# Kernel optimization log

Hardware: AMD Instinct MI355X
Metric: run time of the kernel (lower is better)

The kernel has to match this reference:

```python
"""One inference step (DEPTH layers) of a hybrid decoder trunk: Griffin-style parallel gated merge of
a causal multi-scale pooling mixer (PoolFormer) and a multi-scale retention mixer (RetNet), each
widened with a SiLU gate path, wrapped in sandwich RMSNorm and adaLN shift/scale/gate conditioning.

Inputs:
  x_prompt  (BATCH, SEQ, D_MODEL)           new sequences, positions 0..SEQ-1
  x_sample  (DEC_BATCH, DEC_SEQ, D_MODEL)   new tokens at positions PAST_LEN..PAST_LEN+DEC_SEQ-1
  state_pool (DEPTH, DEC_BATCH, POOL_BUF, D_POOL)       last 15 pooling-branch input rows
  state_ret  (DEPTH, DEC_BATCH, N_HEADS, HEAD_DK, HEAD_DV) retention recurrent state
  c_prompt (BATCH, D_MODEL), c_sample (DEC_BATCH, D_MODEL)  conditioning vectors
  weights (leading DEPTH axis)
Returns tuple:
  (y_prompt (BATCH, SEQ, D_MODEL),
   y_sample (DEC_BATCH, DEC_SEQ, D_MODEL),
   new_state_pool_prompt (DEPTH, BATCH, POOL_BUF, D_POOL),
   new_state_ret_prompt  (DEPTH, BATCH, N_HEADS, HEAD_DK, HEAD_DV),
   new_state_pool_sample (DEPTH, DEC_BATCH, POOL_BUF, D_POOL),
   new_state_ret_sample  (DEPTH, DEC_BATCH, N_HEADS, HEAD_DK, HEAD_DV))
"""
import jax, jax.numpy as jnp
from jax import lax

D_MODEL = 2048
BATCH = 4
SEQ = 2048
DEPTH = 1
DEC_BATCH = 128
DEC_SEQ = 1
PAST_LEN = 16384

D_POOL = D_MODEL // 2
POOL_WINDOWS = (2, 4, 8, 16)
POOL_GROUPS = len(POOL_WINDOWS)
POOL_GROUP_DIM = D_POOL // POOL_GROUPS
POOL_BUF = max(POOL_WINDOWS) - 1
N_HEADS = 8
HEAD_DK = D_MODEL // 16
HEAD_DV = D_MODEL // 8
D_QK = N_HEADS * HEAD_DK
D_V = N_HEADS * HEAD_DV
CHUNK = 128
ROPE_BASE = 10000.0
EPS = 1e-6
D_IN = 2 * D_POOL + 2 * D_QK + 2 * D_V
SPLITS = (D_POOL, 2 * D_POOL, 2 * D_POOL + D_QK, 2 * D_POOL + 2 * D_QK, 2 * D_POOL + 2 * D_QK + D_V)


def rmsnorm(x, g):
    xf = x.astype(jnp.float32)
    xf = xf * lax.rsqrt(jnp.mean(xf * xf, axis=-1, keepdims=True) + EPS)
    return xf * g.astype(jnp.float32)


def rotary(x, start):
    T = x.shape[1]
    half = HEAD_DK // 2
    inv = ROPE_BASE ** (-jnp.arange(half, dtype=jnp.float32) / half)
    pos = start + jnp.arange(T, dtype=jnp.float32)
    ang = pos[:, None] * inv[None, :]
    cos = jnp.cos(ang)[None, :, None, :]
    sin = jnp.sin(ang)[None, :, None, :]
    x1, x2 = x[..., :half], x[..., half:]
    return jnp.concatenate([x1 * cos - x2 * sin, x1 * sin + x2 * cos], axis=-1)


def pool_mixer(xa, buf, start, pool_w, pool_scale):
    B, T, _ = xa.shape
    P = POOL_BUF
    ext = jnp.concatenate([buf.astype(jnp.float32), xa.astype(jnp.float32)], axis=1)
    cs = jnp.concatenate([jnp.zeros((B, 1, D_POOL), jnp.float32), jnp.cumsum(ext, axis=1)], axis=1)
    pos = start + jnp.arange(T)
    outs = []
    for g, w in enumerate(POOL_WINDOWS):
        sl = slice(g * POOL_GROUP_DIM, (g + 1) * POOL_GROUP_DIM)
        win = cs[:, P + 1:P + 1 + T, sl] - cs[:, P + 1 - w:P + 1 - w + T, sl]
        cnt = jnp.minimum(pos + 1, w).astype(jnp.float32)[None, :, None]
        outs.append(win / cnt - ext[:, P:, sl])
    pooled = jnp.stack(outs, axis=2)
    mixed = jnp.einsum('btgc,gcd->btgd', pooled, pool_w).reshape(B, T, D_POOL) * pool_scale
    return mixed, ext[:, -POOL_BUF:]


def retention(q, k, v, S0):
    B, H, T, _ = q.shape
    C = min(CHUNK, T)
    NC = T // C
    lg = jnp.log1p(-jnp.power(2.0, -5.0 - jnp.arange(N_HEADS, dtype=jnp.float32)))
    idx = jnp.arange(C, dtype=jnp.float32)
    diff = idx[:, None] - idx[None, :]
    dmask = jnp.where(diff[None] >= 0, jnp.exp(jnp.maximum(diff, 0.0)[None] * lg[:, None, None]), 0.0)
    q_dec = jnp.exp((idx + 1.0)[None, :] * lg[:, None])[..., None]
    k_dec = jnp.exp((C - 1.0 - idx)[None, :] * lg[:, None])[..., None]
    chunk_dec = jnp.exp(C * lg)[:, None, None]

    def to_chunks(a):
        return jnp.moveaxis(a.reshape(B, H, NC, C, a.shape[-1]), 2, 0)

    def step(S, inp):
        qc, kc, vc = inp
        scores = jnp.einsum('bhld,bhmd->bhlm', qc, kc) * dmask
        o = jnp.einsum('bhlm,bhmv->bhlv', scores, vc) + jnp.einsum('bhld,bhdv->bhlv', qc * q_dec, S)
        S = chunk_dec * S + jnp.einsum('bhld,bhlv->bhdv', kc * k_dec, vc)
        return S, o

    S, o = lax.scan(step, S0, (to_chunks(q), to_chunks(k), to_chunks(v)))
    o = jnp.moveaxis(o, 0, 2).reshape(B, H, T, HEAD_DV)
    return o, S


def mixer_layer(x, c, buf, S0, start, ada_w, ada_b, g_pre, g_post, w_in, pool_w, pool_scale,
                gn_g, w_a_proj, w_b_proj, w_merge, b_merge, w_out):
    B, T, _ = x.shape
    mod = jax.nn.silu(c.astype(jnp.float32)) @ ada_w + ada_b
    shift, scale, gate = jnp.split(mod, 3, axis=-1)
    h = rmsnorm(x, g_pre) * (1.0 + scale[:, None]) + shift[:, None]
    z = h @ w_in
    a_x, a_g, q, k, v, b_g = jnp.split(z, SPLITS, axis=-1)
    y_a, new_buf = pool_mixer(a_x, buf, start, pool_w, pool_scale)
    y_a = y_a * jax.nn.silu(a_g)
    q = rotary(q.reshape(B, T, N_HEADS, HEAD_DK), start)
    k = rotary(k.reshape(B, T, N_HEADS, HEAD_DK), start) * (HEAD_DK ** -0.5)
    v = v.reshape(B, T, N_HEADS, HEAD_DV)
    o, S = retention(q.transpose(0, 2, 1, 3), k.transpose(0, 2, 1, 3), v.transpose(0, 2, 1, 3),
                     S0.astype(jnp.float32))
    o = o.transpose(0, 2, 1, 3)
    mu = jnp.mean(o, axis=-1, keepdims=True)
    var = jnp.mean(jnp.square(o - mu), axis=-1, keepdims=True)
    o = (o - mu) * lax.rsqrt(var + EPS) * gn_g
    y_b = o.reshape(B, T, D_V) * jax.nn.silu(b_g)
    ya = y_a @ w_a_proj
    yb = y_b @ w_b_proj
    gates = jax.nn.sigmoid(h @ w_merge + b_merge)
    g_a, g_b = jnp.split(gates, 2, axis=-1)
    out = rmsnorm((g_a * ya + g_b * yb) @ w_out, g_post)
    y = x.astype(jnp.float32) + gate[:, None] * out
    return y.astype(x.dtype), new_buf.astype(buf.dtype), S.astype(S0.dtype)


def setup_inputs(seed: int = 0) -> dict:
    key = jax.random.key(seed)
    ks = jax.random.split(key, 20)
    f32 = jnp.float32
    nrm = lambda k, shape, s: jax.random.normal(k, shape, f32) * s
    D = D_MODEL
    return {
        'x_prompt': nrm(ks[0], (BATCH, SEQ, D), 1.0),
        'x_sample': nrm(ks[1], (DEC_BATCH, DEC_SEQ, D), 1.0),
        'state_pool': nrm(ks[2], (DEPTH, DEC_BATCH, POOL_BUF, D_POOL), 1.0),
        'state_ret': nrm(ks[3], (DEPTH, DEC_BATCH, N_HEADS, HEAD_DK, HEAD_DV), 0.5),
        'c_prompt': nrm(ks[4], (BATCH, D), 1.0),
        'c_sample': nrm(ks[5], (DEC_BATCH, D), 1.0),
        'ada_w': nrm(ks[6], (DEPTH, D, 3 * D), 0.5 * D ** -0.5),
        'ada_b': nrm(ks[7], (DEPTH, 3 * D), 0.02),
        'g_pre': 1.0 + nrm(ks[8], (DEPTH, D), 0.02),
        'g_post': 1.0 + nrm(ks[9], (DEPTH, D), 0.02),
        'w_in': nrm(ks[10], (DEPTH, D, D_IN), D ** -0.5),
        'pool_w': nrm(ks[11], (DEPTH, POOL_GROUPS, POOL_GROUP_DIM, POOL_GROUP_DIM), POOL_GROUP_DIM ** -0.5),
        'pool_scale': 1.0 + nrm(ks[12], (DEPTH, D_POOL), 0.02),
        'gn_g': 1.0 + nrm(ks[13], (DEPTH, N_HEADS, HEAD_DV), 0.02),
        'w_a_proj': nrm(ks[14], (DEPTH, D_POOL, D), D_POOL ** -0.5),
        'w_b_proj': nrm(ks[15], (DEPTH, D_V, D), D_V ** -0.5),
        'w_merge': nrm(ks[16], (DEPTH, D, 2 * D), D ** -0.5),
        'b_merge': nrm(ks[17], (DEPTH, 2 * D), 0.02),
        'w_out': nrm(ks[18], (DEPTH, D, D), D ** -0.5),
    }


def reference(x_prompt, x_sample, state_pool, state_ret, c_prompt, c_sample, ada_w, ada_b, g_pre, g_post,
              w_in, pool_w, pool_scale, gn_g, w_a_proj, w_b_proj, w_merge, b_merge, w_out):
    xp, xs = x_prompt, x_sample
    pool_p, ret_p, pool_s, ret_s = [], [], [], []
    for l in range(DEPTH):
        params = (ada_w[l], ada_b[l], g_pre[l], g_post[l], w_in[l], pool_w[l], pool_scale[l], gn_g[l],
                  w_a_proj[l], w_b_proj[l], w_merge[l], b_merge[l], w_out[l])
        buf0 = jnp.zeros((xp.shape[0], POOL_BUF, D_POOL), state_pool.dtype)
        S00 = jnp.zeros((xp.shape[0], N_HEADS, HEAD_DK, HEAD_DV), state_ret.dtype)
        xp, bp, sp = mixer_layer(xp, c_prompt, buf0, S00, 0, *params)
        xs, bs, ss = mixer_layer(xs, c_sample, state_pool[l], state_ret[l], PAST_LEN, *params)
        pool_p.append(bp)
        ret_p.append(sp)
        pool_s.append(bs)
        ret_s.append(ss)
    new_pool_prompt = jnp.stack(pool_p, axis=0)
    new_ret_prompt = jnp.stack(ret_p, axis=0)
    new_pool_sample = jnp.stack(pool_s, axis=0)
    new_ret_sample = jnp.stack(ret_s, axis=0)
    return (xp, xs, new_pool_prompt, new_ret_prompt, new_pool_sample, new_ret_sample)
```

## Files before the change

kernel.hip:

```cpp
#include <hip/hip_runtime.h>
#include <cstdio>
#include <cstdint>

#ifndef PH_MASK
#define PH_MASK 255
#endif
#ifndef MK_N_LAUNCHES
#define MK_N_LAUNCHES 1
#endif

namespace pg8 {
#define PG8_LAS __attribute__((address_space(3)))
typedef unsigned short bf16_t;
typedef short bf16x8 __attribute__((ext_vector_type(8)));
typedef float f32x4 __attribute__((ext_vector_type(4)));
typedef unsigned u32x4 __attribute__((ext_vector_type(4)));
typedef unsigned u32x2 __attribute__((ext_vector_type(2)));
constexpr int BM = 256, BK = 64, HALF = 128, HTB = HALF * BK * 2  , STAGE_BYTES = 8 * HTB, NXCD = 8, WGM = 8;

__host__ __device__ __forceinline__ int lds_byte(int r, int c) { const int st = (r >> 4) * 2 + (c >> 5), rr = r & 15, cc = c & 31, ob = rr * 64 + cc * 2; return st * 1024 + (ob ^ (((ob >> 9) & 1) << 5)); }
__host__ __device__ __forceinline__ void stage_rc(int b, int& R, int& C) { const int st = b / 1024, sb = b % 1024, swz = sb ^ (((sb >> 9) & 1) << 5); R = (st >> 1) * 16 + swz / 64; C = (st & 1) * 32 + (swz % 64) / 2; }
__host__ __device__ __forceinline__ int perm32(int rho) { const int n = rho >> 4, i = rho & 15; return 8 * (i >> 2) + 4 * n + (i & 3); }

struct Unit { int pm, pn; };
struct Gemm { const bf16_t* A; const bf16_t* Bt; int K, lda, ldb, a_pn_bytes; };

struct StaticOrder {
    int nM, nN, nwg, G, c;
    __host__ __device__ void init(int M, int N, int G_, int c_) { nM = M / BM; nN = N / BM; nwg = nM * nN; G = G_; c = c_; }
    __host__ __device__ bool next(int i, Unit& u) const {
        const long L = (long)i * G + c; if (L >= nwg) return false;
        int wgid = (int)L; { const int q = nwg / NXCD, r = nwg % NXCD, xcd = wgid % NXCD, off = wgid / NXCD; wgid = (xcd < r ? xcd * (q + 1) : r * (q + 1) + (xcd - r) * q) + off; }
        const int nig = WGM * nN, gid = wgid / nig, fm = gid * WGM, gsz = (nM - fm) < WGM ? (nM - fm) : WGM;
        u.pm = fm + ((wgid % nig) % gsz); u.pn = (wgid % nig) / gsz; return true;
    }
};

__device__ __forceinline__ unsigned cvt_pk_bf16(float lo, float hi) { unsigned r; asm volatile("v_cvt_pk_bf16_f32 %0, %1, %2" : "=v"(r) : "v"(lo), "v"(hi)); return r; }
// ... 526 lines not shown

__device__ __forceinline__ void h_row(Frame& F, const float* xrow, const float* modrow, bf16* orow) {
    const GAS f32x4* xr = (const GAS f32x4*)xrow + F.lane;
    f32x4 v[8]; float s = 0.f;
#pragma unroll
    for (int j = 0; j < 8; ++j) { v[j] = xr[64 * j]; s += (v[j].x * v[j].x + v[j].y * v[j].y) + (v[j].z * v[j].z + v[j].w * v[j].w); }
    const float rstd = 1.0f / sqrtf(wave_sum(s) * (1.0f / DM) + EPS);
    GAS v2u* o8 = (GAS v2u*)orow + F.lane;
#pragma unroll
    for (int j = 0; j < 8; ++j) {
        const int col = 4 * F.lane + 256 * j;
        const f32x4 g = *(const f32x4*)(F.g_pre + col), sh = *(const f32x4*)(modrow + col), sc = *(const f32x4*)(modrow + DM + col);
        const f32x4 o = v[j] * rstd * g * (sc + 1.0f) + sh;
        v2u w; w.x = pk2(o.x, o.y); w.y = pk2(o.z, o.w); o8[64 * j] = w;
    }
}

__device__ __forceinline__ unsigned off_a(unsigned row, unsigned ch) { return 2048u * (row >> 3) + 512u * (ch >> 2) + 64u * (row & 7) + 16u * ((ch & 3) ^ ((row >> 2) & 3)); }
struct RowA { unsigned e, d; };
struct TrA { unsigned t0, t1; };
__device__ __forceinline__ RowA row_addr(unsigned lane) { RowA r; r.e = off_a(lane & 31, lane >> 5); r.d = off_a(lane & 31, 2 + (lane >> 5)) - r.e; return r; }
__device__ __forceinline__ TrA tr_addr(unsigned lane) { const unsigned h = lane >> 5, blk = (lane >> 4) & 1, q = (lane & 15) >> 2, p = lane & 3; TrA t;
    t.t0 = off_a(8 * h + q, 2 * blk + (p >> 1)) + 8 * (p & 1); t.t1 = off_a(8 * h + 4 + q, 2 * blk + (p >> 1)) + 8 * (p & 1); return t; }
__device__ __forceinline__ bf16x8 frag_row(const LAS unsigned char* img, const RowA& ra, int s) { return *(const LAS bf16x8*)(img + (ra.e + (unsigned)(s & 1) * ra.d + 512u * (unsigned)(s >> 1))); }
__device__ __forceinline__ bf16x8 frag_tr(const LAS unsigned char* img, const TrA& ta, int c, int ks) {
    const s16x4 lo = __builtin_bit_cast(s16x4, __builtin_amdgcn_ds_read_tr16_b64_v4i16((LAS s16x4*)(img + ta.t0 + 512 * c + 4096 * ks)));
    const s16x4 hi = __builtin_bit_cast(s16x4, __builtin_amdgcn_ds_read_tr16_b64_v4i16((LAS s16x4*)(img + ta.t1 + 512 * c + 4096 * ks)));
    return __builtin_shufflevector(lo, hi, 0, 1, 2, 3, 4, 5, 6, 7);
}
#define MFMA32(a, b, c) __builtin_amdgcn_mfma_f32_32x32x16_bf16((a), (b), (c), 0, 0, 0)
__device__ __forceinline__ int crow(int reg, int h) { return (reg & 3) + 8 * (reg >> 2) + 4 * h; }

__device__ __forceinline__ void ret_ab_unit(Frame& F, int unit) {
    const int bh = unit >> 1, half = unit & 1, b = bh >> 3, h = bh & 7, lane = F.lane, wave = F.wave, hh = lane >> 5;
    const float lg = lg2gamma(h);
    const float cdec = __builtin_amdgcn_exp2f(128.0f * lg);
    const int ti = wave & 3, tj = (wave >> 2) * 2;
    const TrA ta = tr_addr(lane);
    f32x16 acc[2];
#pragma unroll
    for (int e = 0; e < 16; ++e) { acc[0][e] = 0.f; acc[1][e] = 0.f; }
    const bf16* Zb = F.Z + (size_t)(b * SEQ) * LDZ;
    v4u rk[4], rv[4];
#define AB_LOAD(c) do { _Pragma("unroll") for (int i = 0; i < 4; ++i) { const int n = F.tid + 512 * i, row = n >> 4, ch = n & 15; const bf16* rp = Zb + (size_t)((c) * 128 + row) * LDZ; \
        rk[i] = *(const GAS v4u*)(rp + ZC_K + h * DK + ch * 8); rv[i] = *(const GAS v4u*)(rp + ZC_V + h * DV + half * 128 + ch * 8); } } while (0)
#define AB_STORE(buf) do { _Pragma("unroll") for (int i = 0; i < 4; ++i) { const int n = F.tid + 512 * i, row = n >> 4, ch = n & 15; \
        const float d = __builtin_amdgcn_exp2f((float)(127 - row) * lg); v4u kk = rk[i]; \
        kk.x = pk2(bflo(kk.x) * d, bfhi(kk.x) * d); kk.y = pk2(bflo(kk.y) * d, bfhi(kk.y) * d); kk.z = pk2(bflo(kk.z) * d, bfhi(kk.z) * d); kk.w = pk2(bflo(kk.w) * d, bfhi(kk.w) * d); \
        const unsigned o = (unsigned)(buf) * 65536u + (unsigned)(row >> 5) * 8192u + off_a(row & 31, ch); \
        *(LAS v4u*)(F.lds + o) = kk; *(LAS v4u*)(F.lds + 32768u + o) = rv[i]; } } while (0)
    AB_LOAD(0); AB_STORE(0); __syncthreads();
#pragma unroll 1
    for (int c = 0; c < 16; ++c) {
        if (c + 1 < 16) AB_LOAD(c + 1);
        if (c > 0) {
            bf16* sn = F.SN + ((size_t)(bh * 16 + c) * 256) * 128;
#pragma unroll
            for (int t = 0; t < 2; ++t) { const int dv = half * 128 + 32 * (tj + t) + (lane & 31);
#pragma unroll
                for (int g = 0; g < 4; ++g) { v2u w; w.x = pk2(acc[t][4 * g], acc[t][4 * g + 1]); w.y = pk2(acc[t][4 * g + 2], acc[t][4 * g + 3]);
                    *(GAS v2u*)(sn + (size_t)dv * 128 + 32 * ti + 8 * g + 4 * hh) = w; } }
        }
#pragma unroll
        for (int e = 0; e < 16; ++e) { acc[0][e] *= cdec; acc[1][e] *= cdec; }
        const LAS unsigned char* kb = F.lds + (c & 1) * 65536; const LAS unsigned char* vb = kb + 32768;
#pragma unroll
        for (int kk = 0; kk < 8; ++kk) {
            const bf16x8 a = frag_tr(kb + (kk >> 1) * 8192, ta, ti, kk & 1);
            const bf16x8 b0 = frag_tr(vb + (kk >> 1) * 8192, ta, tj, kk & 1), b1 = frag_tr(vb + (kk >> 1) * 8192, ta, tj + 1, kk & 1);
            acc[0] = MFMA32(a, b0, acc[0]); acc[1] = MFMA32(a, b1, acc[1]);
        }
        if (c + 1 < 16) AB_STORE((c + 1) & 1);
        __syncthreads();
    }
#undef AB_LOAD
#undef AB_STORE
    float* so = F.out + O_RP + (size_t)bh * (DK * DV);
#pragma unroll
    for (int t = 0; t < 2; ++t) { const int dv = half * 128 + 32 * (tj + t) + (lane & 31);
#pragma unroll
        for (int e = 0; e < 16; ++e) so[(size_t)(32 * ti + crow(e, hh)) * DV + dv] = acc[t][e]; }
}

__device__ __forceinline__ void pooled_prompt(Frame& F) {
    const int gt = F.vcu * (NWAVES * 64) + F.tid, NGT = F.G * NWAVES * 64;
    for (int it = gt; it < MP * 128; it += NGT) {
        const int row = it >> 7, q = it & 127, t = row & (SEQ - 1), w = 2 << (q >> 5), cnt = (t + 1 < w) ? t + 1 : w;
        const bf16* p = F.Z + (size_t)row * LDZ + ZC_AX + q * 8;
        float s[8], a[8];
        { const v4u x = *(const GAS v4u*)p; a[0] = bflo(x.x); a[1] = bfhi(x.x); a[2] = bflo(x.y); a[3] = bfhi(x.y); a[4] = bflo(x.z); a[5] = bfhi(x.z); a[6] = bflo(x.w); a[7] = bfhi(x.w); }
#pragma unroll
        for (int e = 0; e < 8; ++e) s[e] = a[e];
        for (int j = 1; j < cnt; ++j) { const v4u x = *(const GAS v4u*)(p - (size_t)j * LDZ);
            s[0] += bflo(x.x); s[1] += bfhi(x.x); s[2] += bflo(x.y); s[3] += bfhi(x.y); s[4] += bflo(x.z); s[5] += bfhi(x.z); s[6] += bflo(x.w); s[7] += bfhi(x.w); }
        const float inv = 1.0f / (float)cnt;
        v4u o; o.x = pk2(s[0] * inv - a[0], s[1] * inv - a[1]); o.y = pk2(s[2] * inv - a[2], s[3] * inv - a[3]); o.z = pk2(s[4] * inv - a[4], s[5] * inv - a[5]); o.w = pk2(s[6] * inv - a[6], s[7] * inv - a[7]);
        *(GAS v4u*)(F.POOLED + (size_t)row * DPOOL + q * 8) = o;
    }
}
__device__ __forceinline__ void pooled_sample(Frame& F) {
    const int gt = F.vcu * (NWAVES * 64) + F.tid, NGT = F.G * NWAVES * 64;
    for (int it = gt; it < MS * 128; it += NGT) {
        const int bs = it >> 7, q = it & 127, w = 2 << (q >> 5);
        const v4u x = *(const GAS v4u*)(F.Z + (size_t)(MP + bs) * LDZ + ZC_AX + q * 8);
        float a[8] = {bflo(x.x), bfhi(x.x), bflo(x.y), bfhi(x.y), bflo(x.z), bfhi(x.z), bflo(x.w), bfhi(x.w)}, s[8];
#pragma unroll
        for (int e = 0; e < 8; ++e) s[e] = a[e];
        const float* sp = F.st_pool + (size_t)bs * 15 * DPOOL + q * 8;
        float* op = F.out + O_PS + (size_t)bs * 15 * DPOOL + q * 8;
#pragma unroll
        for (int i = 14; i >= 0; --i) {
            const f32x4 b0 = *(const f32x4*)(sp + (size_t)i * DPOOL), b1 = *(const f32x4*)(sp + (size_t)i * DPOOL + 4);
            if (i >= 1) { *(f32x4*)(op + (size_t)(i - 1) * DPOOL) = b0; *(f32x4*)(op + (size_t)(i - 1) * DPOOL + 4) = b1; }
            if (15 - i < w) { s[0] += b0.x; s[1] += b0.y; s[2] += b0.z; s[3] += b0.w; s[4] += b1.x; s[5] += b1.y; s[6] += b1.z; s[7] += b1.w; }
        }
        const float inv = 1.0f / (float)w;
        v4u o; o.x = pk2(s[0] * inv - a[0], s[1] * inv - a[1]); o.y = pk2(s[2] * inv - a[2], s[3] * inv - a[3]); o.z = pk2(s[4] * inv - a[4], s[5] * inv - a[5]); o.w = pk2(s[6] * inv - a[6], s[7] * inv - a[7]);
        *(GAS v4u*)(F.POOLED + (size_t)(MP + bs) * DPOOL + q * 8) = o;
    }
}
__device__ __forceinline__ void ret_sample_item(Frame& F, int item) {
    const int bs = item >> 3, h = item & 7, lane = F.lane, wave = F.wave, row = MP + bs;
    const float gam = 1.0f - __builtin_amdgcn_exp2f((float)(-5 - h));
    const bf16* zr = F.Z + (size_t)row * LDZ;
    f32x4 v4; { const v2u x = *(const GAS v2u*)(zr + ZC_V + h * DV + 4 * lane); v4 = (f32x4){bflo(x.x), bfhi(x.x), bflo(x.y), bfhi(x.y)}; }
    const float* s0 = F.st_ret + ((size_t)(bs * NH + h) * DK) * DV + 4 * lane;
    float* s1 = F.out + O_RS + ((size_t)(bs * NH + h) * DK) * DV + 4 * lane;
    f32x4 o4 = (f32x4){0.f, 0.f, 0.f, 0.f};
// ... 6 lines not shown
        const float qd = bf1(zr[ZC_Q + h * DK + dk]), kd = bf1(zr[ZC_K + h * DK + dk]);
        const f32x4 sn = sv[r] * gam + v4 * kd;
        *(f32x4*)(s1 + (size_t)dk * DV) = sn;
        o4 += sn * qd;
    }
    LAS float* part = (LAS float*)(F.lds);
    *(LAS f32x4*)(part + wave * 256 + 4 * lane) = o4;
    __syncthreads();
    if (wave == 0) {
        f32x4 o = *(LAS f32x4*)(part + 4 * lane);
#pragma unroll
        for (int w = 1; w < 8; ++w) o += *(LAS f32x4*)(part + w * 256 + 4 * lane);
        const float mu = wave_sum((o.x + o.y) + (o.z + o.w)) * (1.0f / DV);
        o = o - mu;
        const float var = wave_sum((o.x * o.x + o.y * o.y) + (o.z * o.z + o.w * o.w)) * (1.0f / DV);
        const float rstd = 1.0f / sqrtf(var + EPS);
        const f32x4 g = *(const f32x4*)(F.gn_g + h * DV + 4 * lane);
        const v2u x = *(const GAS v2u*)(zr + ZC_BG + h * DV + 4 * lane);
        o = o * rstd * g; o.x *= bflo(x.x); o.y *= bfhi(x.x); o.z *= bflo(x.y); o.w *= bfhi(x.y);
        v2u wv; wv.x = pk2(o.x, o.y); wv.y = pk2(o.z, o.w);
        *(GAS v2u*)(F.YAB + (size_t)row * LDY + 1024 + h * DV + 4 * lane) = wv;
    }
    __syncthreads();
}

__device__ __forceinline__ void ret_c_unit(Frame& F, int unit) {
    const int bh = unit >> 4, c = unit & 15, b = bh >> 3, h = bh & 7, lane = fresh_lane(), wave = F.wave, hh = lane >> 5, l31 = lane & 31, tid_ = wave * 64 + lane;
    const float lg = lg2gamma(h);
    const int ti = wave & 3, wh = wave >> 2;
    const RowA ra = row_addr(lane); const TrA ta = tr_addr(lane);
    const int rowbase = b * SEQ + c * 128;
    const bf16* Zb = F.Z + (size_t)rowbase * LDZ;
    LAS unsigned char* Qi = F.lds; LAS unsigned char* Ki = F.lds + 32768; LAS unsigned char* Vi = F.lds + 65536;
#pragma unroll
    for (int i = 0; i < 4; ++i) { const int n = tid_ + 512 * i, row = n >> 4, ch = n & 15; const bf16* rp = Zb + (size_t)row * LDZ;
        const v4u q = *(const GAS v4u*)(rp + ZC_Q + h * DK + ch * 8), k = *(const GAS v4u*)(rp + ZC_K + h * DK + ch * 8);
        const unsigned o = (unsigned)(row >> 5) * 8192u + off_a(row & 31, ch);
        *(LAS v4u*)(Qi + o) = q; *(LAS v4u*)(Ki + o) = k; }
#pragma unroll
    for (int i = 0; i < 8; ++i) { const int n = tid_ + 512 * i, row = n >> 5, ch = n & 31;
        const v4u v = *(const GAS v4u*)(Zb + (size_t)row * LDZ + ZC_V + h * DV + ch * 8);
        *(LAS v4u*)(Vi + (unsigned)((row >> 5) * 2 + (ch >> 4)) * 8192u + off_a(row & 31, ch & 15)) = v; }
    __syncthreads();
    f32x16 X[2];
#pragma unroll
    for (int t = 0; t < 2; ++t) {
        const int sj = 2 * wh + t;
#pragma unroll
        for (int e = 0; e < 16; ++e) X[t][e] = 0.f;
        if (sj <= ti) {
#pragma unroll
            for (int ks = 0; ks < 8; ++ks) X[t] = MFMA32(frag_row(Ki + sj * 8192, ra, ks), frag_row(Qi + ti * 8192, ra, ks), X[t]);
        }
    }
    __syncthreads();
#pragma unroll
    for (int t = 0; t < 2; ++t) {
        const int sj = 2 * wh + t;
        if (sj <= ti) {
            const int tt = 32 * ti + l31;
#pragma unroll
            for (int g = 0; g < 4; ++g) {
                float p[4];
#pragma unroll
                for (int e = 0; e < 4; ++e) { const int s = 32 * sj + 8 * g + 4 * hh + e; const float f = __builtin_amdgcn_exp2f(-(float)(s + 1) * lg); p[e] = (s <= tt) ? X[t][4 * g + e] * f : 0.f; }
                v2u w; w.x = pk2(p[0], p[1]); w.y = pk2(p[2], p[3]);
                *(LAS v2u*)(Ki + ti * 8192 + off_a(l31, 4 * sj + g) + 8 * hh) = w;
            }
        }
    }
    __syncthreads();
    f32x16 O[4];
#pragma unroll
    for (int j = 0; j < 4; ++j)
#pragma unroll
        for (int e = 0; e < 16; ++e) O[j][e] = 0.f;
    for (int kk = 0; kk < 2 * (ti + 1); ++kk) {
        const bf16x8 a = frag_row(Ki + ti * 8192, ra, kk);
        const LAS unsigned char* vimg = Vi + ((kk >> 1) * 2 + wh) * 8192;
#pragma unroll
        for (int j = 0; j < 4; ++j) O[j] = MFMA32(a, frag_tr(vimg, ta, j, kk & 1), O[j]);
    }
    if (c > 0) {
        const bf16* sn = F.SN + ((size_t)(bh * 16 + c) * 256) * 128;
#pragma unroll
        for (int ks = 0; ks < 8; ++ks) {
            const bf16x8 a = frag_row(Qi + ti * 8192, ra, ks);
#pragma unroll
            for (int j = 0; j < 4; ++j) {
                const int dv = 128 * wh + 32 * j + l31;
                const bf16x8 bb = __builtin_bit_cast(bf16x8, *(const GAS v4u*)(sn + (size_t)dv * 128 + 16 * ks + 8 * hh));
                O[j] = MFMA32(a, bb, O[j]);
            }
            if (ks & 1) asm volatile("" ::: "memory");
        }
    }
    LAS float* st = (LAS float*)(F.lds + STAT_OFF);
    float mu[16], rs[16];
#pragma unroll
    for (int e = 0; e < 16; ++e) {
        const float f = __builtin_amdgcn_exp2f((float)(crow(e, hh) + 32 * ti + 1) * lg);
        float s = 0.f;
#pragma unroll
        for (int j = 0; j < 4; ++j) { O[j][e] *= f; s += O[j][e]; }
        s += __shfl_xor(s, 1); s += __shfl_xor(s, 2); s += __shfl_xor(s, 4); s += __shfl_xor(s, 8); s += __shfl_xor(s, 16);
        if (l31 == 0) st[(32 * ti + crow(e, hh)) * 2 + wh] = s;
    }
    __syncthreads();
#pragma unroll
    for (int e = 0; e < 16; ++e) { const int r = 32 * ti + crow(e, hh); mu[e] = (st[r * 2] + st[r * 2 + 1]) * (1.0f / DV); }
#pragma unroll
    for (int e = 0; e < 16; ++e) {
        float s = 0.f;
#pragma unroll
        for (int j = 0; j < 4; ++j) { O[j][e] -= mu[e]; s += O[j][e] * O[j][e]; }
        s += __shfl_xor(s, 1); s += __shfl_xor(s, 2); s += __shfl_xor(s, 4); s += __shfl_xor(s, 8); s += __shfl_xor(s, 16);
        if (l31 == 0) st[256 + (32 * ti + crow(e, hh)) * 2 + wh] = s;
    }
    __syncthreads();
#pragma unroll
    for (int e = 0; e < 16; ++e) { const int r = 32 * ti + crow(e, hh); rs[e] = 1.0f / sqrtf((st[256 + r * 2] + st[256 + r * 2 + 1]) * (1.0f / DV) + EPS); }
    float gn[4];
#pragma unroll
    for (int j = 0; j < 4; ++j) gn[j] = F.gn_g[h * DV + 128 * wh + 32 * j + l31];
#pragma unroll
    for (int e = 0; e < 16; ++e) {
        const int row = rowbase + 32 * ti + crow(e, hh);
        const bf16* zr = F.Z + (size_t)row * LDZ + ZC_BG + h * DV + 128 * wh + l31;
        bf16* yr = F.YAB + (size_t)row * LDY + 1024 + h * DV + 128 * wh + l31;
#pragma unroll
        for (int j = 0; j < 4; ++j) yr[32 * j] = (bf16)f2bf(O[j][e] * rs[e] * gn[j] * bf1(zr[32 * j]));
        asm volatile("" ::: "memory");
    }
    __syncthreads();
}

__device__ __forceinline__ void final_row(Frame& F, const float* xrow, float* yrow, const float* ssrow, const float* gaterow) {
    const float s = ssrow[F.lane];
    const float rstd = 1.0f / sqrtf(wave_sum(s) * (1.0f / DM) + EPS);
#pragma unroll
    for (int j = 0; j < 8; ++j) {
        const int col = 4 * F.lane + 256 * j;
        const f32x4 x = *(const f32x4*)(xrow + col), o = *(const f32x4*)(yrow + col), g = *(const f32x4*)(F.g_post + col), gt = *(const f32x4*)(gaterow + col);
        *(f32x4*)(yrow + col) = x + gt * (o * rstd * g);
    }
}

struct Args { const float* in[19]; float* out; unsigned char* ws; int ph_lo, ph_hi; };
constexpr int N_PHASES = 8;
__global__ void __launch_bounds__(NWAVES * 64, 2) hybrid_fwd(Args args) {
    extern __shared__ __attribute__((aligned(16))) unsigned char lds[];
    Frame F;
    F.lds = (LAS unsigned char*)lds;
    F.MISC = (volatile LAS unsigned*)(F.lds + MISC_OFF);
    F.wave = __builtin_amdgcn_readfirstlane((int)threadIdx.x >> 6); F.lane = fresh_lane(); F.tid = F.wave * 64 + F.lane;
    F.G = gridDim.x; { const int bx = blockIdx.x; F.vcu = (F.G % 8 == 0) ? (bx % 8) * (F.G / 8) + bx / 8 : bx; }
    unsigned char* ws = args.ws;
    F.ctl = (gu32*)(ws + WS_CTL);
    F.x_p = args.in[0]; F.x_s = args.in[1]; F.st_pool = args.in[2]; F.st_ret = args.in[3]; F.c_p = args.in[4]; F.c_s = args.in[5]; F.ada_w = args.in[6]; F.ada_b = args.in[7];
    F.g_pre = args.in[8]; F.g_post = args.in[9]; F.w_in = args.in[10]; F.pool_w = args.in[11]; F.pool_scale = args.in[12]; F.gn_g = args.in[13]; F.w_a = args.in[14]; F.w_b = args.in[15];
    F.w_merge = args.in[16]; F.b_merge = args.in[17]; F.w_out = args.in[18]; F.out = args.out;
    F.ropec = (float*)(ws + WS_ROPE); F.ropes = F.ropec + 2049 * 64; F.mod = (float*)(ws + WS_MOD); F.ss = (float*)(ws + WS_SS);
    F.Wcat = (bf16*)(ws + WS_WCAT); F.Wab = (bf16*)(ws + WS_WAB); F.Wout = (bf16*)(ws + WS_WOUT); F.PoolW = (bf16*)(ws + WS_POOLW);
    F.H = (bf16*)(ws + WS_H); F.Z = (bf16*)(ws + WS_Z); F.YAB = (bf16*)(ws + WS_YAB); F.POOLED = (bf16*)(ws + WS_POOLED); F.SN = (bf16*)(ws + WS_SN); F.MB = (bf16*)(ws + WS_MB);
    for (int u = F.tid; u < (LDS_BYTES - LDSCTL_OFF) / 4; u += NWAVES * 64) ((LAS unsigned*)(F.lds + LDSCTL_OFF))[u] = 0u;
    __syncthreads();
    const int lo = args.ph_lo, hi = args.ph_hi;
    XcdBarrier bar; bar.bar = (unsigned*)(F.ctl + CW_BAR); bar.x = 0; bar.st = nullptr; bar.wave = F.wave;
    if (hi - lo > 1) bar = xcd_barrier_post((unsigned*)(F.ctl + CW_BAR), F.MISC + 8, F.wave);
#define IN(k) (lo <= (k) && (k) < hi)
#define PHASE_BEGIN() do { F.lane = fresh_lane(); F.tid = F.wave * 64 + F.lane; } while (0)
#define SEAM(k) do { if (IN(k) && IN((k) + 1)) xcd_barrier(bar); } while (0)
    const int gw = F.vcu * NWAVES + F.wave, NGW = F.G * NWAVES;

    if (((PH_MASK >> 0) & 1) && IN(0)) { PHASE_BEGIN(); p0_prologue(F); } SEAM(0);

    if (((PH_MASK >> 1) & 1) && IN(1)) { PHASE_BEGIN();
        for (int m = gw; m < MP + MS; m += NGW) {
            const float* xr = m < MP ? F.x_p + (size_t)m * DM : F.x_s + (size_t)(m - MP) * DM;
            const float* mr = F.mod + (size_t)(m < MP ? (m >> 11) : 4 + (m - MP)) * 6144;
            h_row(F, xr, mr, F.H + (size_t)m * DM);
        }
    } SEAM(1);

    if (((PH_MASK >> 2) & 1) && IN(2)) { PHASE_BEGIN();
        pg8::Gemm g{F.H, F.Wcat, DM, DM, DM, 0}; pg8::StaticOrder S; S.init(MP, LDZ, F.G, (int)blockIdx.x);
        EpiZ E{F.Z, F.b_merge, F.ropec, F.ropes, F.out + O_PP, F.out + O_PS};
        pg8::gemm_phase<EpiZ, pg8::StaticOrder, true, true>(F.lds + RING_OFF, g, S, E, F.tid);
        PHASE_BEGIN();
        { pg8::Gemm gs{F.H + (size_t)MP * DM, F.Wcat, DM, DM, DM, 0}; pg8::sgemm_phase<EpiZ>(F.lds + RING_OFF, gs, MP, LDZ / 64, F.vcu, F.G, E, F.tid); }
    } SEAM(2);

    if (((PH_MASK >> 3) & 1) && IN(3)) { PHASE_BEGIN();
        for (int u = F.vcu; u < 64; u += F.G) ret_ab_unit(F, u);
        PHASE_BEGIN();
        pooled_prompt(F);
        pooled_sample(F);
        PHASE_BEGIN();
        for (int it = F.vcu; it < MS * NH; it += F.G) ret_sample_item(F, it);
    } SEAM(3);

    if (((PH_MASK >> 4) & 1) && IN(4)) { PHASE_BEGIN();
        for (int u = F.vcu; u < 512; u += F.G) ret_c_unit(F, u);
        PHASE_BEGIN();
        pg8::Gemm g{F.POOLED, F.PoolW, 256, DPOOL, 256, 512}; pg8::StaticOrder S; S.init(MT, DPOOL, F.G, (int)blockIdx.x);
        EpiPool E{F.YAB, F.Z, F.pool_scale};
        pg8::gemm_phase<EpiPool, pg8::StaticOrder, true, true>(F.lds + RING_OFF, g, S, E, F.tid);
    } SEAM(4);

    if (((PH_MASK >> 5) & 1) && IN(5)) { PHASE_BEGIN();
        pg8::Gemm g{F.YAB, F.Wab, LDY, LDY, LDY, 0}; pg8::StaticOrder S; S.init(MP, DM, F.G, (int)blockIdx.x);
        EpiMerge E{F.MB, F.Z};
        pg8::gemm_phase<EpiMerge, pg8::StaticOrder, true, true>(F.lds + RING_OFF, g, S, E, F.tid);
        PHASE_BEGIN();
        { pg8::Gemm gs{F.YAB + (size_t)MP * LDY, F.Wab, LDY, LDY, LDY, 0}; pg8::sgemm_phase<EpiMerge>(F.lds + RING_OFF, gs, MP, DM / 64, F.vcu, F.G, E, F.tid); }
    } SEAM(5);

    if (((PH_MASK >> 6) & 1) && IN(6)) { PHASE_BEGIN();
        pg8::Gemm g{F.MB, F.Wout, DM, DM, DM, 0}; pg8::StaticOrder S; S.init(MP, DM, F.G, (int)blockIdx.x);
        EpiOut E{F.out, F.ss};
        pg8::gemm_phase<EpiOut, pg8::StaticOrder, true, true>(F.lds + RING_OFF, g, S, E, F.tid);
        PHASE_BEGIN();
        { pg8::Gemm gs{F.MB + (size_t)MP * DM, F.Wout, DM, DM, DM, 0}; pg8::sgemm_phase<EpiOut>(F.lds + RING_OFF, gs, MP, DM / 64, F.vcu, F.G, E, F.tid); }
    } SEAM(6);

    if (((PH_MASK >> 7) & 1) && IN(7)) { PHASE_BEGIN();
        for (int m = gw; m < MP + MS; m += NGW) {
            const float* xr = m < MP ? F.x_p + (size_t)m * DM : F.x_s + (size_t)(m - MP) * DM;
            float* yr = F.out + (m < MP ? O_YP + (size_t)m * DM : O_YS + (size_t)(m - MP) * DM);
            const float* gr = F.mod + (size_t)(m < MP ? (m >> 11) : 4 + (m - MP)) * 6144 + 2 * DM;
            final_row(F, xr, yr, F.ss + (size_t)m * 64, gr);
        }
    }
#undef IN
#undef SEAM
}

extern "C" void kernel_launch(void* const* d_in, const int* in_sizes, int n_in, void* d_out, int out_size, void* d_ws, size_t ws_size, hipStream_t stream) {
    static int grid = 0;
    if (grid == 0) {
        if (n_in != 19 || ws_size < WS_END) { fprintf(stderr, "kernel_launch: unexpected inputs (n_in %d, ws %zu)\n", n_in, ws_size); grid = -1; return; }
        int dev = 0, cus = 0, per_cu = 0;
        if (hipGetDevice(&dev) != hipSuccess || hipDeviceGetAttribute(&cus, hipDeviceAttributeMultiprocessorCount, dev) != hipSuccess) { grid = -1; return; }
        if (hipFuncSetAttribute((const void*)hybrid_fwd, hipFuncAttributeMaxDynamicSharedMemorySize, LDS_BYTES) != hipSuccess) { fprintf(stderr, "kernel_launch: hipFuncSetAttribute failed\n"); grid = -1; return; }
        if (hipOccupancyMaxActiveBlocksPerMultiprocessor(&per_cu, (const void*)hybrid_fwd, NWAVES * 64, LDS_BYTES) != hipSuccess || per_cu < 1) { fprintf(stderr, "kernel_launch: occupancy query says %d\n", per_cu); per_cu = 1; }
        (void)hipGetLastError();
        grid = cus;
    }
    if (grid < 0) return;
    (void)hipMemsetAsync((char*)d_ws + WS_CTL, 0, CTL_ZERO_BYTES, stream);
    Args a{};
    for (int i = 0; i < 19; ++i) a.in[i] = (const float*)d_in[i];
    a.out = (float*)d_out; a.ws = (unsigned char*)d_ws;
    if (MK_N_LAUNCHES == 1) { a.ph_lo = 0; a.ph_hi = N_PHASES; hipLaunchKernelGGL(hybrid_fwd, dim3(grid), dim3(NWAVES * 64), LDS_BYTES, stream, a); }
    else for (int p = 0; p < N_PHASES; ++p) { a.ph_lo = p; a.ph_hi = p + 1; hipLaunchKernelGGL(hybrid_fwd, dim3(grid), dim3(NWAVES * 64), LDS_BYTES, stream, a); }
}
```

Baseline: 978.7 us.

## Split retention state-accumulation units finer and restructure chunk intra/inter loads

The retention inter-chunk state accumulation is split into 256 smaller units (64x64 tiles, 4 active waves) instead of 64, with a two-deep register prefetch, and the chunk states are stored in a fragment-ready layout. The per-chunk kernel loads those fragments straight into registers, overlapping them with the Q/K/V staging, and stages the gated output through LDS for coalesced stores. The prompt pooling loop is unrolled to issue all 16 loads up front. A REP_PHASE repeat macro is added for per-phase timing and is off by default. The aim is more parallelism and latency hiding in phase 3/4, at the cost of half the waves sitting idle in the state units and more register pressure.

```diff
diff --git a/kernel.hip b/kernel.hip
--- a/kernel.hip
+++ b/kernel.hip
@@ -4,6 +4,10 @@
 
 #ifndef PH_MASK
 #define PH_MASK 255
+#endif
+#ifndef REP_PHASE
+#define REP_PHASE -1
+#define REP_N 1
 #endif
 #ifndef MK_N_LAUNCHES
 #define MK_N_LAUNCHES 1
@@ -596,54 +600,48 @@
 __device__ __forceinline__ int crow(int reg, int h) { return (reg & 3) + 8 * (reg >> 2) + 4 * h; }
 
 __device__ __forceinline__ void ret_ab_unit(Frame& F, int unit) {
-    const int bh = unit >> 1, half = unit & 1, b = bh >> 3, h = bh & 7, lane = F.lane, wave = F.wave, hh = lane >> 5;
+    const int bh = unit >> 3, dh = (unit >> 2) & 1, dq = unit & 3, b = bh >> 3, h = bh & 7, lane = fresh_lane(), wave = F.wave, hh = lane >> 5, tid_ = wave * 64 + lane;
     const float lg = lg2gamma(h);
     const float cdec = __builtin_amdgcn_exp2f(128.0f * lg);
-    const int ti = wave & 3, tj = (wave >> 2) * 2;
+    const int di = wave & 1, dj = (wave >> 1) & 1;
     const TrA ta = tr_addr(lane);
-    f32x16 acc[2];
-#pragma unroll
-    for (int e = 0; e < 16; ++e) { acc[0][e] = 0.f; acc[1][e] = 0.f; }
+    f32x16 acc;
+#pragma unroll
+    for (int e = 0; e < 16; ++e) acc[e] = 0.f;
     const bf16* Zb = F.Z + (size_t)(b * SEQ) * LDZ;
-    v4u rk[4], rv[4];
-#define AB_LOAD(c) do { _Pragma("unroll") for (int i = 0; i < 4; ++i) { const int n = F.tid + 512 * i, row = n >> 4, ch = n & 15; const bf16* rp = Zb + (size_t)((c) * 128 + row) * LDZ; \
-        rk[i] = *(const GAS v4u*)(rp + ZC_K + h * DK + ch * 8); rv[i] = *(const GAS v4u*)(rp + ZC_V + h * DV + half * 128 + ch * 8); } } while (0)
-#define AB_STORE(buf) do { _Pragma("unroll") for (int i = 0; i < 4; ++i) { const int n = F.tid + 512 * i, row = n >> 4, ch = n & 15; \
-        const float d = __builtin_amdgcn_exp2f((float)(127 - row) * lg); v4u kk = rk[i]; \
+    v4u r0[4], r1[4];
+#define AB_LOAD(c, R) do { _Pragma("unroll") for (int i = 0; i < 2; ++i) { const int n = tid_ + 512 * i, row = n >> 3, ch = n & 7; const bf16* rp = Zb + (size_t)((c) * 128 + row) * LDZ; \
+        R[i] = *(const GAS v4u*)(rp + ZC_K + h * DK + dh * 64 + ch * 8); R[2 + i] = *(const GAS v4u*)(rp + ZC_V + h * DV + dq * 64 + ch * 8); } } while (0)
+#define AB_STORE(buf, R) do { _Pragma("unroll") for (int i = 0; i < 2; ++i) { const int n = tid_ + 512 * i, row = n >> 3, ch = n & 7; \
+        const float d = __builtin_amdgcn_exp2f((float)(127 - row) * lg); v4u kk = R[i]; \
         kk.x = pk2(bflo(kk.x) * d, bfhi(kk.x) * d); kk.y = pk2(bflo(kk.y) * d, bfhi(kk.y) * d); kk.z = pk2(bflo(kk.z) * d, bfhi(kk.z) * d); kk.w = pk2(bflo(kk.w) * d, bfhi(kk.w) * d); \
         const unsigned o = (unsigned)(buf) * 65536u + (unsigned)(row >> 5) * 8192u + off_a(row & 31, ch); \
-        *(LAS v4u*)(F.lds + o) = kk; *(LAS v4u*)(F.lds + 32768u + o) = rv[i]; } } while (0)
-    AB_LOAD(0); AB_STORE(0); __syncthreads();
+        *(LAS v4u*)(F.lds + o) = kk; *(LAS v4u*)(F.lds + 32768u + o) = R[2 + i]; } } while (0)
+#define AB_STEP(c, RC, RN) do { \
+        if ((c) + 2 < 16) AB_LOAD((c) + 2, RC); \
+        if (wave < 4) { \
+            if ((c) > 0) { v4u w0, w1; w0.x = pk2(acc[0], acc[1]); w0.y = pk2(acc[2], acc[3]); w0.z = pk2(acc[4], acc[5]); w0.w = pk2(acc[6], acc[7]); \
+                w1.x = pk2(acc[8], acc[9]); w1.y = pk2(acc[10], acc[11]); w1.z = pk2(acc[12], acc[13]); w1.w = pk2(acc[14], acc[15]); \
+                bf16* sn = F.SN + ((((size_t)(bh * 16 + (c)) * 32 + (2 * dh + di) * 8 + (2 * dq + dj)) * 64 + lane) * 16); \
+                *(GAS v4u*)sn = w0; *(GAS v4u*)(sn + 8) = w1; } \
+            _Pragma("unroll") for (int e = 0; e < 16; ++e) acc[e] *= cdec; \
+            const LAS unsigned char* kb = F.lds + ((c) & 1) * 65536; const LAS unsigned char* vb = kb + 32768; \
+            _Pragma("unroll") for (int kk = 0; kk < 8; ++kk) acc = MFMA32(frag_tr(kb + (kk >> 1) * 8192, ta, di, kk & 1), frag_tr(vb + (kk >> 1) * 8192, ta, dj, kk & 1), acc); \
+        } \
+        if ((c) + 1 < 16) AB_STORE(((c) + 1) & 1, RN); \
+        __syncthreads(); } while (0)
+    AB_LOAD(0, r0); AB_LOAD(1, r1); AB_STORE(0, r0); __syncthreads();
 #pragma unroll 1
-    for (int c = 0; c < 16; ++c) {
-        if (c + 1 < 16) AB_LOAD(c + 1);
-        if (c > 0) {
-            bf16* sn = F.SN + ((size_t)(bh * 16 + c) * 256) * 128;
-#pragma unroll
-            for (int t = 0; t < 2; ++t) { const int dv = half * 128 + 32 * (tj + t) + (lane & 31);
-#pragma unroll
-                for (int g = 0; g < 4; ++g) { v2u w; w.x = pk2(acc[t][4 * g], acc[t][4 * g + 1]); w.y = pk2(acc[t][4 * g + 2], acc[t][4 * g + 3]);
-                    *(GAS v2u*)(sn + (size_t)dv * 128 + 32 * ti + 8 * g + 4 * hh) = w; } }
-        }
-#pragma unroll
-        for (int e = 0; e < 16; ++e) { acc[0][e] *= cdec; acc[1][e] *= cdec; }
-        const LAS unsigned char* kb = F.lds + (c & 1) * 65536; const LAS unsigned char* vb = kb + 32768;
-#pragma unroll
-        for (int kk = 0; kk < 8; ++kk) {
-            const bf16x8 a = frag_tr(kb + (kk >> 1) * 8192, ta, ti, kk & 1);
-            const bf16x8 b0 = frag_tr(vb + (kk >> 1) * 8192, ta, tj, kk & 1), b1 = frag_tr(vb + (kk >> 1) * 8192, ta, tj + 1, kk & 1);
-            acc[0] = MFMA32(a, b0, acc[0]); acc[1] = MFMA32(a, b1, acc[1]);
-        }
-        if (c + 1 < 16) AB_STORE((c + 1) & 1);
-        __syncthreads();
-    }
+    for (int c = 0; c < 16; c += 2) { AB_STEP(c, r0, r1); AB_STEP(c + 1, r1, r0); }
 #undef AB_LOAD
 #undef AB_STORE
-    float* so = F.out + O_RP + (size_t)bh * (DK * DV);
-#pragma unroll
-    for (int t = 0; t < 2; ++t) { const int dv = half * 128 + 32 * (tj + t) + (lane & 31);
-#pragma unroll
-        for (int e = 0; e < 16; ++e) so[(size_t)(32 * ti + crow(e, hh)) * DV + dv] = acc[t][e]; }
+#undef AB_STEP
+    if (wave < 4) {
+        float* so = F.out + O_RP + (size_t)bh * (DK * DV);
+        const int dv = 64 * dq + 32 * dj + (lane & 31);
+#pragma unroll
+        for (int e = 0; e < 16; ++e) so[(size_t)(64 * dh + 32 * di + crow(e, hh)) * DV + dv] = acc[e];
+    }
 }
 
 __device__ __forceinline__ void pooled_prompt(Frame& F) {
@@ -651,13 +649,14 @@
     for (int it = gt; it < MP * 128; it += NGT) {
         const int row = it >> 7, q = it & 127, t = row & (SEQ - 1), w = 2 << (q >> 5), cnt = (t + 1 < w) ? t + 1 : w;
         const bf16* p = F.Z + (size_t)row * LDZ + ZC_AX + q * 8;
-        float s[8], a[8];
-        { const v4u x = *(const GAS v4u*)p; a[0] = bflo(x.x); a[1] = bfhi(x.x); a[2] = bflo(x.y); a[3] = bfhi(x.y); a[4] = bflo(x.z); a[5] = bfhi(x.z); a[6] = bflo(x.w); a[7] = bfhi(x.w); }
-#pragma unroll
-        for (int e = 0; e < 8; ++e) s[e] = a[e];
-        for (int j = 1; j < cnt; ++j) { const v4u x = *(const GAS v4u*)(p - (size_t)j * LDZ);
-            s[0] += bflo(x.x); s[1] += bfhi(x.x); s[2] += bflo(x.y); s[3] += bfhi(x.y); s[4] += bflo(x.z); s[5] += bfhi(x.z); s[6] += bflo(x.w); s[7] += bfhi(x.w); }
+        v4u x[16];
+#pragma unroll
+        for (int j = 0; j < 16; ++j) x[j] = (j < cnt) ? *(const GAS v4u*)(p - (size_t)j * LDZ) : (v4u){0u, 0u, 0u, 0u};
+        float s[8] = {0.f, 0.f, 0.f, 0.f, 0.f, 0.f, 0.f, 0.f};
+#pragma unroll
+        for (int j = 0; j < 16; ++j) { s[0] += bflo(x[j].x); s[1] += bfhi(x[j].x); s[2] += bflo(x[j].y); s[3] += bfhi(x[j].y); s[4] += bflo(x[j].z); s[5] += bfhi(x[j].z); s[6] += bflo(x[j].w); s[7] += bfhi(x[j].w); }
         const float inv = 1.0f / (float)cnt;
+        const float a[8] = {bflo(x[0].x), bfhi(x[0].x), bflo(x[0].y), bfhi(x[0].y), bflo(x[0].z), bfhi(x[0].z), bflo(x[0].w), bfhi(x[0].w)};
         v4u o; o.x = pk2(s[0] * inv - a[0], s[1] * inv - a[1]); o.y = pk2(s[2] * inv - a[2], s[3] * inv - a[3]); o.z = pk2(s[4] * inv - a[4], s[5] * inv - a[5]); o.w = pk2(s[6] * inv - a[6], s[7] * inv - a[7]);
         *(GAS v4u*)(F.POOLED + (size_t)row * DPOOL + q * 8) = o;
     }
@@ -730,15 +729,30 @@
     const int rowbase = b * SEQ + c * 128;
     const bf16* Zb = F.Z + (size_t)rowbase * LDZ;
     LAS unsigned char* Qi = F.lds; LAS unsigned char* Ki = F.lds + 32768; LAS unsigned char* Vi = F.lds + 65536;
-#pragma unroll
-    for (int i = 0; i < 4; ++i) { const int n = tid_ + 512 * i, row = n >> 4, ch = n & 15; const bf16* rp = Zb + (size_t)row * LDZ;
-        const v4u q = *(const GAS v4u*)(rp + ZC_Q + h * DK + ch * 8), k = *(const GAS v4u*)(rp + ZC_K + h * DK + ch * 8);
-        const unsigned o = (unsigned)(row >> 5) * 8192u + off_a(row & 31, ch);
-        *(LAS v4u*)(Qi + o) = q; *(LAS v4u*)(Ki + o) = k; }
-#pragma unroll
-    for (int i = 0; i < 8; ++i) { const int n = tid_ + 512 * i, row = n >> 5, ch = n & 31;
-        const v4u v = *(const GAS v4u*)(Zb + (size_t)row * LDZ + ZC_V + h * DV + ch * 8);
-        *(LAS v4u*)(Vi + (unsigned)((row >> 5) * 2 + (ch >> 4)) * 8192u + off_a(row & 31, ch & 15)) = v; }
+    {
+        v4u rq[4], rk[4], rv[8];
+#pragma unroll
+        for (int i = 0; i < 4; ++i) { const int n = tid_ + 512 * i, row = n >> 4, ch = n & 15; const bf16* rp = Zb + (size_t)row * LDZ;
+            rq[i] = *(const GAS v4u*)(rp + ZC_Q + h * DK + ch * 8); rk[i] = *(const GAS v4u*)(rp + ZC_K + h * DK + ch * 8); }
+#pragma unroll
+        for (int i = 0; i < 8; ++i) { const int n = tid_ + 512 * i, row = n >> 5, ch = n & 31; rv[i] = *(const GAS v4u*)(Zb + (size_t)row * LDZ + ZC_V + h * DV + ch * 8); }
+#pragma unroll
+        for (int i = 0; i < 4; ++i) { const int n = tid_ + 512 * i, row = n >> 4, ch = n & 15; const unsigned o = (unsigned)(row >> 5) * 8192u + off_a(row & 31, ch);
+            *(LAS v4u*)(Qi + o) = rq[i]; *(LAS v4u*)(Ki + o) = rk[i]; }
+#pragma unroll
+        for (int i = 0; i < 8; ++i) { const int n = tid_ + 512 * i, row = n >> 5, ch = n & 31;
+            *(LAS v4u*)(Vi + (unsigned)((row >> 5) * 2 + (ch >> 4)) * 8192u + off_a(row & 31, ch & 15)) = rv[i]; }
+    }
+    const bf16* snb = F.SN + (((size_t)(bh * 16 + c) * 32) * 64 + lane) * 16;
+    v4u sf[2][2][4];
+    if (c > 0) {
+#pragma unroll
+        for (int i = 0; i < 2; ++i)
+#pragma unroll
+            for (int s2 = 0; s2 < 2; ++s2)
+#pragma unroll
+                for (int j = 0; j < 4; ++j) sf[i][s2][j] = *(const GAS v4u*)(snb + (size_t)(i * 8 + 4 * wh + j) * 1024 + 8 * s2);
+    }
     __syncthreads();
     f32x16 X[2];
 #pragma unroll
@@ -767,12 +781,29 @@
             }
         }
     }
-    __syncthreads();
     f32x16 O[4];
 #pragma unroll
     for (int j = 0; j < 4; ++j)
 #pragma unroll
         for (int e = 0; e < 16; ++e) O[j][e] = 0.f;
+    const unsigned qb = 2048u * (l31 >> 3) + 64u * (l31 & 7) + 8u * hh, qm = (l31 >> 2) & 3;
+    const LAS unsigned char* Qt = Qi + ti * 8192 + qb;
+#define QFRAG(i, s2) __builtin_shufflevector(*(const LAS s16x4*)(Qt + 512 * (i) + 16 * ((2 * (s2)) ^ qm)), *(const LAS s16x4*)(Qt + 512 * (i) + 16 * ((2 * (s2) + 1) ^ qm)), 0, 1, 2, 3, 4, 5, 6, 7)
+    if (c > 0) {
+#pragma unroll
+        for (int i = 0; i < 2; ++i)
+#pragma unroll
+            for (int s2 = 0; s2 < 2; ++s2) { const bf16x8 a = QFRAG(i, s2);
+#pragma unroll
+                for (int j = 0; j < 4; ++j) O[j] = MFMA32(a, __builtin_bit_cast(bf16x8, sf[i][s2][j]), O[j]); }
+#pragma unroll
+        for (int i = 0; i < 2; ++i)
+#pragma unroll
+            for (int s2 = 0; s2 < 2; ++s2)
+#pragma unroll
+                for (int j = 0; j < 4; ++j) sf[i][s2][j] = *(const GAS v4u*)(snb + (size_t)((i + 2) * 8 + 4 * wh + j) * 1024 + 8 * s2);
+    }
+    __syncthreads();
     for (int kk = 0; kk < 2 * (ti + 1); ++kk) {
         const bf16x8 a = frag_row(Ki + ti * 8192, ra, kk);
         const LAS unsigned char* vimg = Vi + ((kk >> 1) * 2 + wh) * 8192;
@@ -780,19 +811,14 @@
         for (int j = 0; j < 4; ++j) O[j] = MFMA32(a, frag_tr(vimg, ta, j, kk & 1), O[j]);
     }
     if (c > 0) {
-        const bf16* sn = F.SN + ((size_t)(bh * 16 + c) * 256) * 128;
-#pragma unroll
-        for (int ks = 0; ks < 8; ++ks) {
-            const bf16x8 a = frag_row(Qi + ti * 8192, ra, ks);
-#pragma unroll
-            for (int j = 0; j < 4; ++j) {
-                const int dv = 128 * wh + 32 * j + l31;
-                const bf16x8 bb = __builtin_bit_cast(bf16x8, *(const GAS v4u*)(sn + (size_t)dv * 128 + 16 * ks + 8 * hh));
-                O[j] = MFMA32(a, bb, O[j]);
-            }
-            if (ks & 1) asm volatile("" ::: "memory");
-        }
-    }
+#pragma unroll
+        for (int i = 0; i < 2; ++i)
+#pragma unroll
+            for (int s2 = 0; s2 < 2; ++s2) { const bf16x8 a = QFRAG(i + 2, s2);
+#pragma unroll
+                for (int j = 0; j < 4; ++j) O[j] = MFMA32(a, __builtin_bit_cast(bf16x8, sf[i][s2][j]), O[j]); }
+    }
+#undef QFRAG
     LAS float* st = (LAS float*)(F.lds + STAT_OFF);
     float mu[16], rs[16];
 #pragma unroll
@@ -818,17 +844,24 @@
     __syncthreads();
 #pragma unroll
     for (int e = 0; e < 16; ++e) { const int r = 32 * ti + crow(e, hh); rs[e] = 1.0f / sqrtf((st[256 + r * 2] + st[256 + r * 2 + 1]) * (1.0f / DV) + EPS); }
-    float gn[4];
-#pragma unroll
-    for (int j = 0; j < 4; ++j) gn[j] = F.gn_g[h * DV + 128 * wh + 32 * j + l31];
-#pragma unroll
-    for (int e = 0; e < 16; ++e) {
-        const int row = rowbase + 32 * ti + crow(e, hh);
-        const bf16* zr = F.Z + (size_t)row * LDZ + ZC_BG + h * DV + 128 * wh + l31;
-        bf16* yr = F.YAB + (size_t)row * LDY + 1024 + h * DV + 128 * wh + l31;
-#pragma unroll
-        for (int j = 0; j < 4; ++j) yr[32 * j] = (bf16)f2bf(O[j][e] * rs[e] * gn[j] * bf1(zr[32 * j]));
-        asm volatile("" ::: "memory");
+    LAS float* T = (LAS float*)F.lds;
+#pragma unroll
+    for (int j = 0; j < 4; ++j) {
+        const float g = F.gn_g[h * DV + 128 * wh + 32 * j + l31];
+#pragma unroll
+        for (int e = 0; e < 16; ++e) T[(32 * ti + crow(e, hh)) * 256 + 128 * wh + 32 * j + l31] = O[j][e] * rs[e] * g;
+    }
+    __syncthreads();
+    {
+        v4u bg[8];
+#pragma unroll
+        for (int i = 0; i < 8; ++i) { const int n = tid_ + 512 * i, row = n >> 5, ch = n & 31; bg[i] = *(const GAS v4u*)(Zb + (size_t)row * LDZ + ZC_BG + h * DV + ch * 8); }
+#pragma unroll
+        for (int i = 0; i < 8; ++i) { const int n = tid_ + 512 * i, row = n >> 5, ch = n & 31;
+            const f32x4 t0 = *(const LAS f32x4*)(T + row * 256 + ch * 8), t1 = *(const LAS f32x4*)(T + row * 256 + ch * 8 + 4);
+            v4u o; o.x = pk2(t0.x * bflo(bg[i].x), t0.y * bfhi(bg[i].x)); o.y = pk2(t0.z * bflo(bg[i].y), t0.w * bfhi(bg[i].y));
+            o.z = pk2(t1.x * bflo(bg[i].z), t1.y * bfhi(bg[i].z)); o.w = pk2(t1.z * bflo(bg[i].w), t1.w * bfhi(bg[i].w));
+            *(GAS v4u*)(F.YAB + (size_t)(rowbase + row) * LDY + 1024 + h * DV + ch * 8) = o; }
     }
     __syncthreads();
 }
@@ -871,9 +904,9 @@
 #define SEAM(k) do { if (IN(k) && IN((k) + 1)) xcd_barrier(bar); } while (0)
     const int gw = F.vcu * NWAVES + F.wave, NGW = F.G * NWAVES;
 
-    if (((PH_MASK >> 0) & 1) && IN(0)) { PHASE_BEGIN(); p0_prologue(F); } SEAM(0);
-
-    if (((PH_MASK >> 1) & 1) && IN(1)) { PHASE_BEGIN();
+    if (((PH_MASK >> 0) & 1) && IN(0)) for (int rep_ = 0; rep_ < (REP_PHASE == 0 ? REP_N : 1); ++rep_) { PHASE_BEGIN(); p0_prologue(F); } SEAM(0);
+
+    if (((PH_MASK >> 1) & 1) && IN(1)) for (int rep_ = 0; rep_ < (REP_PHASE == 1 ? REP_N : 1); ++rep_) { PHASE_BEGIN();
         for (int m = gw; m < MP + MS; m += NGW) {
             const float* xr = m < MP ? F.x_p + (size_t)m * DM : F.x_s + (size_t)(m - MP) * DM;
             const float* mr = F.mod + (size_t)(m < MP ? (m >> 11) : 4 + (m - MP)) * 6144;
@@ -881,7 +914,7 @@
         }
     } SEAM(1);
 
-    if (((PH_MASK >> 2) & 1) && IN(2)) { PHASE_BEGIN();
+    if (((PH_MASK >> 2) & 1) && IN(2)) for (int rep_ = 0; rep_ < (REP_PHASE == 2 ? REP_N : 1); ++rep_) { PHASE_BEGIN();
         pg8::Gemm g{F.H, F.Wcat, DM, DM, DM, 0}; pg8::StaticOrder S; S.init(MP, LDZ, F.G, (int)blockIdx.x);
         EpiZ E{F.Z, F.b_merge, F.ropec, F.ropes, F.out + O_PP, F.out + O_PS};
         pg8::gemm_phase<EpiZ, pg8::StaticOrder, true, true>(F.lds + RING_OFF, g, S, E, F.tid);
@@ -889,8 +922,8 @@
         { pg8::Gemm gs{F.H + (size_t)MP * DM, F.Wcat, DM, DM, DM, 0}; pg8::sgemm_phase<EpiZ>(F.lds + RING_OFF, gs, MP, LDZ / 64, F.vcu, F.G, E, F.tid); }
     } SEAM(2);
 
-    if (((PH_MASK >> 3) & 1) && IN(3)) { PHASE_BEGIN();
-        for (int u = F.vcu; u < 64; u += F.G) ret_ab_unit(F, u);
+    if (((PH_MASK >> 3) & 1) && IN(3)) for (int rep_ = 0; rep_ < (REP_PHASE == 3 ? REP_N : 1); ++rep_) { PHASE_BEGIN();
+        for (int u = F.vcu; u < 256; u += F.G) ret_ab_unit(F, u);
         PHASE_BEGIN();
         pooled_prompt(F);
         pooled_sample(F);
@@ -898,7 +931,7 @@
         for (int it = F.vcu; it < MS * NH; it += F.G) ret_sample_item(F, it);
     } SEAM(3);
 
-    if (((PH_MASK >> 4) & 1) && IN(4)) { PHASE_BEGIN();
+    if (((PH_MASK >> 4) & 1) && IN(4)) for (int rep_ = 0; rep_ < (REP_PHASE == 4 ? REP_N : 1); ++rep_) { PHASE_BEGIN();
         for (int u = F.vcu; u < 512; u += F.G) ret_c_unit(F, u);
         PHASE_BEGIN();
         pg8::Gemm g{F.POOLED, F.PoolW, 256, DPOOL, 256, 512}; pg8::StaticOrder S; S.init(MT, DPOOL, F.G, (int)blockIdx.x);
@@ -906,7 +939,7 @@
         pg8::gemm_phase<EpiPool, pg8::StaticOrder, true, true>(F.lds + RING_OFF, g, S, E, F.tid);
     } SEAM(4);
 
-    if (((PH_MASK >> 5) & 1) && IN(5)) { PHASE_BEGIN();
+    if (((PH_MASK >> 5) & 1) && IN(5)) for (int rep_ = 0; rep_ < (REP_PHASE == 5 ? REP_N : 1); ++rep_) { PHASE_BEGIN();
         pg8::Gemm g{F.YAB, F.Wab, LDY, LDY, LDY, 0}; pg8::StaticOrder S; S.init(MP, DM, F.G, (int)blockIdx.x);
         EpiMerge E{F.MB, F.Z};
         pg8::gemm_phase<EpiMerge, pg8::StaticOrder, true, true>(F.lds + RING_OFF, g, S, E, F.tid);
@@ -914,7 +947,7 @@
         { pg8::Gemm gs{F.YAB + (size_t)MP * LDY, F.Wab, LDY, LDY, LDY, 0}; pg8::sgemm_phase<EpiMerge>(F.lds + RING_OFF, gs, MP, DM / 64, F.vcu, F.G, E, F.tid); }
     } SEAM(5);
 
-    if (((PH_MASK >> 6) & 1) && IN(6)) { PHASE_BEGIN();
+    if (((PH_MASK >> 6) & 1) && IN(6)) for (int rep_ = 0; rep_ < (REP_PHASE == 6 ? REP_N : 1); ++rep_) { PHASE_BEGIN();
         pg8::Gemm g{F.MB, F.Wout, DM, DM, DM, 0}; pg8::StaticOrder S; S.init(MP, DM, F.G, (int)blockIdx.x);
         EpiOut E{F.out, F.ss};
         pg8::gemm_phase<EpiOut, pg8::StaticOrder, true, true>(F.lds + RING_OFF, g, S, E, F.tid);
@@ -922,7 +955,7 @@
         { pg8::Gemm gs{F.MB + (size_t)MP * DM, F.Wout, DM, DM, DM, 0}; pg8::sgemm_phase<EpiOut>(F.lds + RING_OFF, gs, MP, DM / 64, F.vcu, F.G, E, F.tid); }
     } SEAM(6);
 
-    if (((PH_MASK >> 7) & 1) && IN(7)) { PHASE_BEGIN();
+    if (((PH_MASK >> 7) & 1) && IN(7)) for (int rep_ = 0; rep_ < (REP_PHASE == 7 ? REP_N : 1); ++rep_) { PHASE_BEGIN();
         for (int m = gw; m < MP + MS; m += NGW) {
             const float* xr = m < MP ? F.x_p + (size_t)m * DM : F.x_s + (size_t)(m - MP) * DM;
             float* yr = F.out + (m < MP ? O_YP + (size_t)m * DM : O_YS + (size_t)(m - MP) * DM);
```

After: 902.4 us. -7.8%, faster.
